# Kernel optimization log

Hardware: AMD Instinct MI355X
Metric: run time of the kernel (lower is better)

Reference implementation:

```python
import math
import jax, jax.numpy as jnp
from jax import lax

D_MODEL = 1024
BATCH = 8
SEQ = 2048
DEPTH = 4
DEC_BATCH = 2
DEC_SEQ = 8192

N_MIXERS = 3
GRID_W = 64
Q_BLOCK = 128
RMS_EPS = 1e-6
D_FF = 2816

REL_BUCKETS = 32
REL_MAX_DIST = 128
N_BIAS_HEADS = 16

MLA_HEADS = 16
MLA_Q_LORA = 512
MLA_KV_LORA = 256
MLA_NOPE = 64
MLA_ROPE = 32
MLA_V = 64
ROPE_THETA = 10000.0

DIFF_HEADS = 8
DIFF_QK = 64
DIFF_V = 2 * DIFF_QK

NA_HEADS = 16
NA_HEAD_DIM = 64
NA_KR = 8
NA_KC = 16


def rms_norm(x, g):
    xf = x.astype(jnp.float32)
    y = xf * lax.rsqrt(jnp.mean(xf * xf, axis=-1, keepdims=True) + RMS_EPS)
    return (y * g.astype(jnp.float32)).astype(x.dtype)


def swiglu(h, w_gate, w_up, w_down):
    return (jax.nn.silu(h @ w_gate) * (h @ w_up)) @ w_down


def rope(x, pos):
    half = x.shape[-1] // 2
    freqs = ROPE_THETA ** (-jnp.arange(half, dtype=jnp.float32) / half)
    ang = pos.astype(jnp.float32)[:, None] * freqs[None, :]
    cos = jnp.cos(ang)[:, None, :]
    sin = jnp.sin(ang)[:, None, :]
    x1 = x[..., :half].astype(jnp.float32)
    x2 = x[..., half:].astype(jnp.float32)
    return jnp.concatenate([x1 * cos - x2 * sin, x1 * sin + x2 * cos], axis=-1).astype(x.dtype)


def t5_bucket(rel):
    half = REL_BUCKETS // 2
    max_exact = half // 2
    n = jnp.abs(rel)
    nf = jnp.maximum(n, max_exact).astype(jnp.float32)
    big = max_exact + (jnp.log(nf / max_exact) / math.log(REL_MAX_DIST / max_exact)
                       * (half - max_exact)).astype(jnp.int32)
    big = jnp.minimum(big, half - 1)
    return jnp.where(rel > 0, half, 0) + jnp.where(n < max_exact, n, big)


def t5_bias_block(table, q_start, n_keys):
    qpos = q_start + jnp.arange(Q_BLOCK)
    kpos = jnp.arange(n_keys)
    b = t5_bucket(kpos[None, :] - qpos[:, None])
    return jnp.transpose(table[b], (2, 0, 1)).astype(jnp.float32)


def dense_attention_blocks(q, k, table, mix):
    B, N, Hm, dk = q.shape
    nb = N // Q_BLOCK
    qb = q.reshape(B, nb, Q_BLOCK, Hm, dk).transpose(1, 0, 2, 3, 4)

    def one(args):
        i, q_i = args
        s = jnp.einsum('bqhd,bkhd->bhqk', q_i, k).astype(jnp.float32)
        s = s + t5_bias_block(table, i * Q_BLOCK, N)[None]
        return mix(jax.nn.softmax(s, axis=-1))

    out = lax.map(one, (jnp.arange(nb), qb))
    return out.transpose(1, 0, 2, 3, 4).reshape(B, N, out.shape[-2], out.shape[-1])


def mla_mixer(h, w_dq, g_q, w_uq, w_dkv, g_kv, w_uk, w_uv, w_o, table):
    B, N, _ = h.shape
    pos = jnp.arange(N)
    c_q = rms_norm(h @ w_dq, g_q)
    q = (c_q @ w_uq).reshape(B, N, MLA_HEADS, MLA_NOPE + MLA_ROPE)
    q_rope = rope(q[..., MLA_NOPE:], pos)
    kv = h @ w_dkv
    c_kv = rms_norm(kv[..., :MLA_KV_LORA], g_kv)
    k_rope = rope(kv[..., MLA_KV_LORA:][:, :, None, :], pos)
    k_nope = (c_kv @ w_uk).reshape(B, N, MLA_HEADS, MLA_NOPE)
    v = (c_kv @ w_uv).reshape(B, N, MLA_HEADS, MLA_V)
    scale = (MLA_NOPE + MLA_ROPE) ** -0.5
    qf = jnp.concatenate([q[..., :MLA_NOPE], q_rope], axis=-1) * scale
    kf = jnp.concatenate([k_nope, jnp.broadcast_to(k_rope, (B, N, MLA_HEADS, MLA_ROPE))], axis=-1)

    def mix(p):
        return jnp.einsum('bhqk,bkhd->bqhd', p.astype(v.dtype), v)

    o = dense_attention_blocks(qf, kf, table, mix)
    return o.reshape(B, N, MLA_HEADS * MLA_V) @ w_o


def diff_mixer(h, w_q, w_k, w_v, lam_q1, lam_k1, lam_q2, lam_k2, g_sub, w_o, table, lam_init):
    B, N, _ = h.shape
    q = (h @ w_q).reshape(B, N, 2 * DIFF_HEADS, DIFF_QK) * (DIFF_QK ** -0.5)
    k = (h @ w_k).reshape(B, N, 2 * DIFF_HEADS, DIFF_QK)
    v = (h @ w_v).reshape(B, N, DIFF_HEADS, DIFF_V)
    lam = (jnp.exp(jnp.sum(lam_q1.astype(jnp.float32) * lam_k1.astype(jnp.float32)))
           - jnp.exp(jnp.sum(lam_q2.astype(jnp.float32) * lam_k2.astype(jnp.float32)))
           + lam_init)

    def mix(p):
        p = p.reshape(B, DIFF_HEADS, 2, Q_BLOCK, N)
        a = p[:, :, 0] - lam * p[:, :, 1]
        return jnp.einsum('bhqk,bkhd->bqhd', a.astype(v.dtype), v)

    o = dense_attention_blocks(q, k, table, mix)
    o = rms_norm(o, g_sub) * (1.0 - lam_init)
    return o.reshape(B, N, DIFF_HEADS * DIFF_V) @ w_o


def na_mixer(h, w_qkv, rpb, w_o):
    B, N, _ = h.shape
    rows = N // GRID_W
    kr = min(NA_KR, rows)
    kc = NA_KC
    qkv = (h @ w_qkv).reshape(B, rows, GRID_W, 3, NA_HEADS, NA_HEAD_DIM)
    q = qkv[:, :, :, 0] * (NA_HEAD_DIM ** -0.5)
    k = qkv[:, :, :, 1]
    v = qkv[:, :, :, 2]
    c = jnp.arange(GRID_W)
    col_idx = jnp.clip(c - kc // 2, 0, GRID_W - kc)[:, None] + jnp.arange(kc)[None, :]
    col_off = col_idx - c[:, None] + (NA_KC - 1)
    r = jnp.arange(rows)
    row_start = jnp.clip(r - kr // 2, 0, rows - kr)

    def one(args):
        r_i, rs, q_r = args
        k_blk = lax.dynamic_slice_in_dim(k, rs, kr, axis=1)
        v_blk = lax.dynamic_slice_in_dim(v, rs, kr, axis=1)
        k_g = k_blk[:, :, col_idx]
        v_g = v_blk[:, :, col_idx]
        s = jnp.einsum('bchd,bacehd->bhcae', q_r, k_g).astype(jnp.float32)
        row_off = rs + jnp.arange(kr) - r_i + (NA_KR - 1)
        bias = rpb[:, row_off[:, None, None], col_off[None, :, :]]
        s = s + jnp.transpose(bias, (0, 2, 1, 3)).astype(jnp.float32)[None]
        p = jax.nn.softmax(s.reshape(B, NA_HEADS, GRID_W, kr * kc), axis=-1)
        p = p.reshape(B, NA_HEADS, GRID_W, kr, kc)
        return jnp.einsum('bhcae,bacehd->bchd', p.astype(v.dtype), v_g)

    out = lax.map(one, (r, row_start, q.transpose(1, 0, 2, 3, 4)))
    out = out.transpose(1, 0, 2, 3, 4).reshape(B, N, NA_HEADS * NA_HEAD_DIM)
    return out @ w_o


def trunk(x, norm_g, final_g, ffn_w_gate, ffn_w_up, ffn_w_down, rel_bias_table,
          mla_w_dq, mla_g_q, mla_w_uq, mla_w_dkv, mla_g_kv, mla_w_uk, mla_w_uv, mla_w_o,
          diff_w_q, diff_w_k, diff_w_v, diff_lam_q1, diff_lam_k1, diff_lam_q2, diff_lam_k2,
          diff_g_sub, diff_w_o, na_w_qkv, na_rpb, na_w_o):
    for i in range(DEPTH):
        x = x + 0.5 * swiglu(rms_norm(x, norm_g[i, 0]), ffn_w_gate[i, 0], ffn_w_up[i, 0], ffn_w_down[i, 0])
        hn = rms_norm(x, norm_g[i, 1])
        m, j = i % N_MIXERS, i // N_MIXERS
        if m == 0:
            y = mla_mixer(hn, mla_w_dq[j], mla_g_q[j], mla_w_uq[j], mla_w_dkv[j], mla_g_kv[j],
                          mla_w_uk[j], mla_w_uv[j], mla_w_o[j], rel_bias_table)
        elif m == 1:
            lam_init = 0.8 - 0.6 * math.exp(-0.3 * i)
            y = diff_mixer(hn, diff_w_q[j], diff_w_k[j], diff_w_v[j], diff_lam_q1[j], diff_lam_k1[j],
                           diff_lam_q2[j], diff_lam_k2[j], diff_g_sub[j], diff_w_o[j],
                           rel_bias_table, lam_init)
        else:
            y = na_mixer(hn, na_w_qkv[j], na_rpb[j], na_w_o[j])
        x = x + y
        x = x + 0.5 * swiglu(rms_norm(x, norm_g[i, 2]), ffn_w_gate[i, 1], ffn_w_up[i, 1], ffn_w_down[i, 1])
    return rms_norm(x, final_g)


def setup_inputs(seed: int = 0) -> dict:
    key = jax.random.key(seed)
    ks = iter(jax.random.split(key, 40))
    n_a = len(range(0, DEPTH, N_MIXERS))
    n_b = len(range(1, DEPTH, N_MIXERS))
    n_c = len(range(2, DEPTH, N_MIXERS))
    D = D_MODEL

    def w(shape, fan_in):
        return jax.random.normal(next(ks), shape, jnp.float32) * fan_in ** -0.5

    def gain(shape):
        return 1.0 + 0.05 * jax.random.normal(next(ks), shape, jnp.float32)

    def small(shape, s):
        return s * jax.random.normal(next(ks), shape, jnp.float32)

    return {
        'x_prompt': jax.random.normal(next(ks), (BATCH, SEQ, D), jnp.float32),
        'x_sample': jax.random.normal(next(ks), (DEC_BATCH, DEC_SEQ, D), jnp.float32),
        'norm_g': gain((DEPTH, 3, D)),
        'final_g': gain((D,)),
        'ffn_w_gate': w((DEPTH, 2, D, D_FF), D),
        'ffn_w_up': w((DEPTH, 2, D, D_FF), D),
        'ffn_w_down': w((DEPTH, 2, D_FF, D), D_FF),
        'rel_bias_table': small((REL_BUCKETS, N_BIAS_HEADS), 0.5),
        'mla_w_dq': w((n_a, D, MLA_Q_LORA), D),
        'mla_g_q': gain((n_a, MLA_Q_LORA)),
        'mla_w_uq': w((n_a, MLA_Q_LORA, MLA_HEADS * (MLA_NOPE + MLA_ROPE)), MLA_Q_LORA),
        'mla_w_dkv': w((n_a, D, MLA_KV_LORA + MLA_ROPE), D),
        'mla_g_kv': gain((n_a, MLA_KV_LORA)),
        'mla_w_uk': w((n_a, MLA_KV_LORA, MLA_HEADS * MLA_NOPE), MLA_KV_LORA),
        'mla_w_uv': w((n_a, MLA_KV_LORA, MLA_HEADS * MLA_V), MLA_KV_LORA),
        'mla_w_o': w((n_a, MLA_HEADS * MLA_V, D), MLA_HEADS * MLA_V),
        'diff_w_q': w((n_b, D, 2 * DIFF_HEADS * DIFF_QK), D),
        'diff_w_k': w((n_b, D, 2 * DIFF_HEADS * DIFF_QK), D),
        'diff_w_v': w((n_b, D, DIFF_HEADS * DIFF_V), D),
        'diff_lam_q1': small((n_b, DIFF_QK), 0.1),
        'diff_lam_k1': small((n_b, DIFF_QK), 0.1),
        'diff_lam_q2': small((n_b, DIFF_QK), 0.1),
        'diff_lam_k2': small((n_b, DIFF_QK), 0.1),
        'diff_g_sub': gain((n_b, DIFF_V)),
        'diff_w_o': w((n_b, DIFF_HEADS * DIFF_V, D), DIFF_HEADS * DIFF_V),
        'na_w_qkv': w((n_c, D, 3 * NA_HEADS * NA_HEAD_DIM), D),
        'na_rpb': small((n_c, NA_HEADS, 2 * NA_KR - 1, 2 * NA_KC - 1), 0.2),
        'na_w_o': w((n_c, NA_HEADS * NA_HEAD_DIM, D), NA_HEADS * NA_HEAD_DIM),
    }


def reference(x_prompt, x_sample, norm_g, final_g, ffn_w_gate, ffn_w_up, ffn_w_down, rel_bias_table,
              mla_w_dq, mla_g_q, mla_w_uq, mla_w_dkv, mla_g_kv, mla_w_uk, mla_w_uv, mla_w_o,
              diff_w_q, diff_w_k, diff_w_v, diff_lam_q1, diff_lam_k1, diff_lam_q2, diff_lam_k2,
              diff_g_sub, diff_w_o, na_w_qkv, na_rpb, na_w_o):
    y_prompt = trunk(x_prompt, norm_g, final_g, ffn_w_gate, ffn_w_up, ffn_w_down, rel_bias_table,
                     mla_w_dq, mla_g_q, mla_w_uq, mla_w_dkv, mla_g_kv, mla_w_uk, mla_w_uv, mla_w_o,
                     diff_w_q, diff_w_k, diff_w_v, diff_lam_q1, diff_lam_k1, diff_lam_q2, diff_lam_k2,
                     diff_g_sub, diff_w_o, na_w_qkv, na_rpb, na_w_o)
    y_sample = trunk(x_sample, norm_g, final_g, ffn_w_gate, ffn_w_up, ffn_w_down, rel_bias_table,
                     mla_w_dq, mla_g_q, mla_w_uq, mla_w_dkv, mla_g_kv, mla_w_uk, mla_w_uv, mla_w_o,
                     diff_w_q, diff_w_k, diff_w_v, diff_lam_q1, diff_lam_k1, diff_lam_q2, diff_lam_k2,
                     diff_g_sub, diff_w_o, na_w_qkv, na_rpb, na_w_o)
    return (y_prompt, y_sample)
```

## Files before the change

kernel.hip:

```cpp
#include <hip/hip_runtime.h>
#include <hip/hip_cooperative_groups.h>
#include <cstdio>
#include <cstdint>
#include <cmath>
namespace cg = cooperative_groups;

#define LAS __attribute__((address_space(3)))
#define DI __device__ __forceinline__
typedef unsigned short bf16_t;
typedef short bf16x8 __attribute__((ext_vector_type(8)));
typedef short s16x4 __attribute__((ext_vector_type(4)));
typedef float f32x4 __attribute__((ext_vector_type(4)));
typedef float f32x16 __attribute__((ext_vector_type(16)));
typedef unsigned u32x4 __attribute__((ext_vector_type(4)));
typedef unsigned u32x2 __attribute__((ext_vector_type(2)));

constexpr int T = 32768, DM = 1024, FF = 2816;
constexpr float LOG2E = 1.4426950408889634f;
constexpr float EPS = 1e-6f;
constexpr size_t MiB = 1024ull * 1024ull;
constexpr size_t OFF_A = 0;
constexpr size_t OFF_BIG = 64 * MiB;
constexpr size_t OFF_W = 320 * MiB;
constexpr size_t OFF_MISC = 368 * MiB;
// ... 335 lines not shown
  } else {
#pragma unroll 8
    for (int i = 0; i < 32; ++i) { const int kk = 2 * i + (lane >> 5); scr[kk * 33 + (lane & 31)] = 0.f; }
  }
  asm volatile("s_waitcnt vmcnt(0) lgkmcnt(0)" ::: "memory"); __builtin_amdgcn_wave_barrier();
  const int c = lane & 7;
  float g[8];
#pragma unroll
  for (int e = 0; e < 8; ++e) g[e] = (gain ? gain[k0 + 8 * c + e] : 1.f) * scale;
#pragma unroll
  for (int j = 0; j < 4; ++j) {
    const int n = (lane >> 3) + 8 * j; const LAS float* s = scr + (8 * c) * 33 + n;
    u32x4 o; o.x = cvt_pk(s[0] * g[0], s[33] * g[1]); o.y = cvt_pk(s[66] * g[2], s[99] * g[3]); o.z = cvt_pk(s[132] * g[4], s[165] * g[5]); o.w = cvt_pk(s[198] * g[6], s[231] * g[7]);
    *(u32x4*)(dst + (size_t)(drow0 + n) * K + k0 + 8 * c) = o;
  }
  asm volatile("s_waitcnt lgkmcnt(0)" ::: "memory"); __builtin_amdgcn_wave_barrier();
}
DI void conv_job(const float* src, int ld, int scol0, bf16_t* dst, int K, int drow0, int nrows, const float* gain, float scale, LAS float* scr, int gw, int ngw, int lane, int rmode = 0) {
  const int nkb = K / 64, nblk = nrows / 32, items = nkb * nblk;
  for (int it = gw; it < items; it += ngw) { const int nb = it / nkb, kb = it % nkb; const bool rp = rmode == 1 ? (nb % 3 == 2) : (rmode == 2 ? nb == nblk - 1 : false);
    conv_block(src, ld, scol0 + 32 * nb, dst, K, drow0 + 32 * nb, 64 * kb, gain, scale, scr, lane, rp); }
}
DI void conv_gu(const float* wg, const float* wu, bf16_t* dst, const float* gain, LAS float* scr, int gw, int ngw, int lane) {
  const int nkb = 16, items = nkb * (5632 / 32);
  for (int it = gw; it < items; it += ngw) {
    const int nb = it / nkb, kb = it % nkb, row0 = 32 * nb, pn = row0 >> 8, wi = row0 & 255;
    const float* src = wi < 128 ? wg : wu; const int scol = pn * 128 + (wi & 127);
    conv_block(src, FF, scol, dst, 1024, row0, 64 * kb, gain, 1.f, scr, lane);
  }
}

DI void sincos_f(float a, float& s, float& c) {
  const float kq = rintf(a * 0.636619772f);
  float y = fmaf(-kq, 1.57079637e+00f, a); y = fmaf(-kq, -4.37113883e-08f, y);
  const float y2 = y * y;
  const float sp = y + y * y2 * (-1.66666667e-01f + y2 * (8.33333333e-03f + y2 * (-1.98412698e-04f + y2 * 2.75573192e-06f)));
  const float cp = 1.f + y2 * (-0.5f + y2 * (4.16666667e-02f + y2 * (-1.38888889e-03f + y2 * (2.48015873e-05f + y2 * -2.75573192e-07f))));
  const int q = ((int)kq) & 3;
  float ss = (q & 1) ? cp : sp, cc = (q & 1) ? sp : cp;
  if (q == 1) cc = -cc; else if (q == 2) { ss = -ss; cc = -cc; } else if (q == 3) ss = -ss;
  s = ss; c = cc;
}

struct ConvItem { const float* src; int ld; int scol; bf16_t* dst; int K; int drow; int k0; const float* gain; float scale; bool rp; };
DI void conv_load(const ConvItem& c, int lane, float (&tmp)[32], f32x4 (&g)[2]) {
  const int l31 = lane & 31, scl = c.rp ? (((l31 >> 3) << 2) + (l31 & 3) + (((l31 >> 2) & 1) << 4)) : l31;
  if (c.src) {
#pragma unroll
    for (int i = 0; i < 32; ++i) { const int kk = 2 * i + (lane >> 5); tmp[i] = __builtin_nontemporal_load(c.src + (size_t)(c.k0 + kk) * c.ld + c.scol + scl); }
  } else {
#pragma unroll
    for (int i = 0; i < 32; ++i) tmp[i] = 0.f;
  }
  if (c.gain) { const f32x4* gp = (const f32x4*)(c.gain + c.k0 + 8 * (lane & 7)); g[0] = gp[0]; g[1] = gp[1]; }
  else { g[0] = (f32x4){1.f, 1.f, 1.f, 1.f}; g[1] = g[0]; }
}
DI void conv_proc(const ConvItem& c, int lane, const float (&tmp)[32], const f32x4 (&g)[2], LAS float* scr) {
#pragma unroll
  for (int i = 0; i < 32; ++i) { const int kk = 2 * i + (lane >> 5); scr[kk * 33 + (lane & 31)] = tmp[i]; }
  asm volatile("s_waitcnt lgkmcnt(0)" ::: "memory"); __builtin_amdgcn_wave_barrier();
  const int cc = lane & 7; const f32x4 g0 = g[0] * c.scale, g1 = g[1] * c.scale;
#pragma unroll
  for (int j = 0; j < 4; ++j) {
    const int n = (lane >> 3) + 8 * j; const LAS float* sp = scr + (8 * cc) * 33 + n;
    u32x4 o; o.x = cvt_pk(sp[0] * g0[0], sp[33] * g0[1]); o.y = cvt_pk(sp[66] * g0[2], sp[99] * g0[3]); o.z = cvt_pk(sp[132] * g1[0], sp[165] * g1[1]); o.w = cvt_pk(sp[198] * g1[2], sp[231] * g1[3]);
    *(u32x4*)(c.dst + (size_t)(c.drow + n) * c.K + c.k0 + 8 * cc) = o;
  }
  asm volatile("s_waitcnt lgkmcnt(0)" ::: "memory"); __builtin_amdgcn_wave_barrier();
}

DI void conv_phase(KP p, int layer, LAS unsigned char* lds) {
  const int tid = opaque_tid(), wid = tid >> 6, lane = tid & 63;
  LAS float* scr = (LAS float*)(lds + wid * 8448);
  const int gw = blockIdx.x * 8 + wid, ngw = gridDim.x * 8;
  unsigned char* ws = p->ws;
  const float* ng = p->in[2] + (size_t)layer * 3 * DM;
  bf16_t* WM = (bf16_t*)(ws + OFF_W + W_MIX);
  const int mx = layer % 3, j = layer / 3;
  const float* g1 = ng + DM;
  auto decode = [&](int f, ConvItem& c) __attribute__((always_inline)) -> bool {
    int r = f; c.scale = 1.f; c.rp = false; c.gain = nullptr;
#define CJ_PLAIN(SRC, LD, SCOL0, DST, KK, DROW0, NROWS, GAIN, SCALE, RMODE) { const int nkb_ = (KK) / 64, nblk_ = (NROWS) / 32, items_ = nkb_ * nblk_; \
      if (r < items_) { const int nb_ = r % nblk_, kb_ = r / nblk_; c.src = (SRC);     c.ld = (LD); c.scol = (SCOL0) + 32 * nb_; c.dst = (DST); c.K = (KK); c.drow = (DROW0) + 32 * nb_; c.k0 = 64 * kb_; \
        c.gain = (GAIN); c.scale = (SCALE); c.rp = (RMODE) == 1 ? (nb_ % 3 == 2) : ((RMODE) == 2 ? nb_ == nblk_ - 1 : false); return true; } r -= items_; }
    for (int s2 = 0; s2 < 2; ++s2) {
      const size_t wo_ = ((size_t)layer * 2 + s2) * DM * FF;
      { const int items_ = 16 * (5632 / 32);
        if (r < items_) { const int nb_ = r % 176, kb_ = r / 176, row0 = 32 * nb_, pn_ = row0 >> 8, wi = row0 & 255;
          c.src = (wi < 128 ? p->in[4] : p->in[5]) + wo_; c.ld = FF; c.scol = pn_ * 128 + (wi & 127); c.dst = (bf16_t*)(ws + OFF_W + (s2 ? W_GU1 : W_GU0)); c.K = 1024; c.drow = row0; c.k0 = 64 * kb_;
          c.gain = ng + (s2 ? 2 * DM : 0); return true; } r -= items_; }
      CJ_PLAIN(p->in[6] + wo_, DM, 0, (bf16_t*)(ws + OFF_W + (s2 ? W_DN1 : W_DN0)), FF, 0, DM, (const float*)nullptr, 1.f, 0)
    }
    if (mx == 0) {
      bf16_t* wc_ = WM; bf16_t* wq = wc_ + 1024 * 1024; bf16_t* wkv = wq + 1536 * 512; bf16_t* wo = wkv + 2048 * 256;
      CJ_PLAIN(p->in[8] + (size_t)j * 1024 * 512, 512, 0, wc_, 1024, 0, 512, g1, 1.f, 0)
      CJ_PLAIN(p->in[11] + (size_t)j * 1024 * 288, 288, 0, wc_, 1024, 512, 288, g1, 1.f, 2)
      CJ_PLAIN((const float*)nullptr, 0, 0, wc_, 1024, 800, 224, (const float*)nullptr, 1.f, 0)
      CJ_PLAIN(p->in[10] + (size_t)j * 512 * 1536, 1536, 0, wq, 512, 0, 1536, p->in[9] + j * 512, 0.10206207261596575f * LOG2E, 1)
      CJ_PLAIN(p->in[13] + (size_t)j * 256 * 1024, 1024, 0, wkv, 256, 0, 1024, p->in[12] + j * 256, 1.f, 0)
      CJ_PLAIN(p->in[14] + (size_t)j * 256 * 1024, 1024, 0, wkv, 256, 1024, 1024, p->in[12] + j * 256, 1.f, 0)
      CJ_PLAIN(p->in[15] + (size_t)j * 1024 * 1024, 1024, 0, wo, 1024, 0, 1024, (const float*)nullptr, 1.f, 0)
    } else if (mx == 1) {
      bf16_t* wqkv = WM; bf16_t* wo = wqkv + 3072 * 1024;
      CJ_PLAIN(p->in[16], 1024, 0, wqkv, 1024, 0, 1024, g1, 0.125f * LOG2E, 0)
      CJ_PLAIN(p->in[17], 1024, 0, wqkv, 1024, 1024, 1024, g1, 1.f, 0)
      CJ_PLAIN(p->in[18], 1024, 0, wqkv, 1024, 2048, 1024, g1, 1.f, 0)
      CJ_PLAIN(p->in[24], 1024, 0, wo, 1024, 0, 1024, (const float*)nullptr, 1.f, 0)
    } else {
      bf16_t* wqkv = WM; bf16_t* wo = wqkv + 3072 * 1024;
      CJ_PLAIN(p->in[25], 3072, 0, wqkv, 1024, 0, 1024, g1, 0.125f * LOG2E, 0)
      CJ_PLAIN(p->in[25], 3072, 1024, wqkv, 1024, 1024, 2048, g1, 1.f, 0)
      CJ_PLAIN(p->in[27], 1024, 0, wo, 1024, 0, 1024, (const float*)nullptr, 1.f, 0)
    }
#undef CJ_PLAIN
    return false;
  };
  {
    ConvItem cur, nxt; float ta[32], tb[32]; f32x4 ga[2], gb[2];
    bool v = decode(gw, cur);
    if (v) conv_load(cur, lane, ta, ga);
    for (int f = gw; v;) {
      const int fn = f + ngw; const bool vn = decode(fn, nxt);
      if (vn) conv_load(nxt, lane, tb, gb);
      conv_proc(cur, lane, ta, ga, scr);
      cur = nxt;
#pragma unroll
      for (int i = 0; i < 32; ++i) ta[i] = tb[i];
      ga[0] = gb[0]; ga[1] = gb[1]; v = vn; f = fn;
    }
  }
  if (layer == 0) {
    bf16_t* XB = (bf16_t*)(ws + OFF_XR); float* P4 = (float*)(ws + OFF_P4);
    for (int row = gw; row < T; row += ngw) {
      const float* xr = row < 16384 ? p->in[0] + (size_t)row * DM : p->in[1] + (size_t)(row - 16384) * DM;
      float ss = 0.f;
#pragma unroll
      for (int q = 0; q < 4; ++q) {
        const f32x4 v = *(const f32x4*)(xr + 256 * q + 4 * lane);
        *(u32x2*)(XB + (size_t)row * DM + 256 * q + 4 * lane) = pk4(v);
        ss += (v[0] * v[0] + v[1] * v[1]) + (v[2] * v[2] + v[3] * v[3]);
      }
#pragma unroll
      for (int o = 1; o < 64; o <<= 1) ss += __shfl_xor(ss, o);
      if (lane < 4) P4[(size_t)lane * T + row] = lane == 0 ? ss : 0.f;
    }
    float* rope = (float*)(ws + OFF_ROPE);
    for (int e = blockIdx.x * 512 + tid; e < 8192 * 16; e += gridDim.x * 512) {
      const int pos = e >> 4, dd = e & 15; float s, c; sincos_f((float)pos * FREQ[dd], s, c);
      rope[e] = c; rope[8192 * 16 + e] = s;
    }
  }
}

constexpr int ATT_KB = 0, ATT_VB = 26624, ATT_LUT = 63488;
DI int crow(int reg, int h) { return (reg & 3) + 8 * (reg >> 2) + 4 * h; }

typedef float f32x2v __attribute__((ext_vector_type(2)));
constexpr float ATT_THR = 8.f;

template <int DK, int DV, int MODE>
DI void flash_pass(LAS unsigned char* lds, const bf16_t* Qw, int ldq, const bf16_t* Kb, int ldk, const bf16_t* Vseq, int c0, int kv0, int L, int ntiles,
                   int rel0, const LAS float* lut, int ka0, int ri, int rs_w, int cw, f32x16 (&O)[DV / 32], float& ltot) {
  constexpr int KSTR = DK * 2 + 16, KBUF = 64 * KSTR, VSTR = 144, VBUF = DV * VSTR, KC8 = DK / 8, NKC = 64 * KC8, KI = (NKC + 511) / 512, VI = DV * 8 / 512;
  const int tid = opaque_tid(), lane = tid & 63, r = lane & 31, hh = lane >> 5;
#define FA_BAR do { asm volatile("s_waitcnt lgkmcnt(0)" ::: "memory"); __builtin_amdgcn_s_barrier(); asm volatile("" ::: "memory"); } while (0)
  bf16x8 qf[DK / 16];
#pragma unroll
  for (int kk = 0; kk < DK / 16; ++kk) qf[kk] = *(const bf16x8*)(Qw + (size_t)r * ldq + 16 * kk + 8 * hh);
#pragma unroll
  for (int db = 0; db < DV / 32; ++db)
#pragma unroll
    for (int i = 0; i < 16; ++i) O[db][i] = 0.f;
  float mrun = -INFINITY, lsum = 0.f;
  unsigned nacolp[8];
  if (MODE == 1) {
    const int c = cw + r; int cs = c - 8; cs = cs < 0 ? 0 : (cs > 48 ? 48 : cs);
#pragma unroll
    for (int q = 0; q < 8; ++q) { unsigned wv = 0;
#pragma unroll
      for (int b4 = 0; b4 < 4; ++b4) { const int j = 4 * q + b4, kb = j >> 4, i = j & 15; const int e = 32 * kb + (i & 3) + 8 * (i >> 2) + 4 * hh; const bool valid = (e >= cs) && (e < cs + 16);
        wv |= (unsigned)(valid ? (e - c + 15) * 4 : 31 * 4) << (8 * b4); }
      nacolp[q] = wv; }
  }
  u32x4 kr[KI], vr[VI];
  int krow_[KI], kc8_[KI];
#pragma unroll
  for (int i = 0; i < KI; ++i) { const int c = tid + 512 * i; krow_[i] = c / KC8; kc8_[i] = c % KC8; }
#define FA_LOADK(t) do { _Pragma("unroll") for (int i = 0; i < KI; ++i) if (tid + 512 * i < NKC) kr[i] = *(const u32x4*)(Kb + (size_t)((t) * 64 + krow_[i]) * ldk + kc8_[i] * 8); } while (0)
#define FA_LOADV(t) do { _Pragma("unroll") for (int i = 0; i < VI; ++i) { const int c = tid + 512 * i, cg_ = c0 + (c >> 3); vr[i] = *(const u32x4*)(Vseq + (size_t)cg_ * L + ((kv0 + 64 * ((t) + cg_)) & (L - 1)) + (c & 7) * 8); } } while (0)
#define FA_STOREK(b) do { _Pragma("unroll") for (int i = 0; i < KI; ++i) if (tid + 512 * i < NKC) *(LAS u32x4*)(lds + ATT_KB + (b) * KBUF + krow_[i] * KSTR + kc8_[i] * 16) = kr[i]; } while (0)
#define FA_STOREV(b) do { _Pragma("unroll") for (int i = 0; i < VI; ++i) { const int c = tid + 512 * i; LAS unsigned char* vp_ = lds + ATT_VB + (b) * VBUF + (c >> 3) * VSTR + ((c & 7) >> 1) * 32 + (c & 1) * 8; \
    u32x2 lo_, hi_; lo_.x = vr[i].x; lo_.y = vr[i].y; hi_.x = vr[i].z; hi_.y = vr[i].w; *(LAS u32x2*)vp_ = lo_; *(LAS u32x2*)(vp_ + 16) = hi_; } } while (0)
#define FA_SCORE(dst, bvar, tt) do { float cadd_ = 0.f; if (MODE == 0) { const int d0_ = rel0 + 64 * (tt); cadd_ = (d0_ - 31 >= 91) ? cpos : ((d0_ + 63 <= -91) ? cneg : 0.f); }     \
      const float mb_ = (mrun == -INFINITY) ? 0.f : mrun; bvar = mb_; const float init_ = cadd_ - mb_;     \
      _Pragma("unroll") for (int kb = 0; kb < 2; ++kb) { bf16x8 kf_[DK / 16]; \
      _Pragma("unroll") for (int kk = 0; kk < DK / 16; ++kk) \
        kf_[kk] = *(const LAS bf16x8*)(lds + ATT_KB + ((tt) & 1) * KBUF + (32 * kb + r) * KSTR + (16 * kk + 8 * hh) * 2); \
      _Pragma("unroll") for (int i = 0; i < 16; ++i) dst[kb][i] = init_; \
      _Pragma("unroll") for (int kk = 0; kk < DK / 16; ++kk) dst[kb] = __builtin_amdgcn_mfma_f32_32x32x16_bf16(kf_[kk], qf[kk], dst[kb], 0, 0, 0); } } while (0)
  auto part1 = [&](f32x16 (&st)[2], float mbase, int t) __attribute__((always_inline)) {
    if (MODE == 0) {
      const int d0 = rel0 + 64 * t;
      if (!(d0 - 31 >= 91) && !(d0 + 63 <= -91)) {
        const LAS float* lp = lut + (d0 - r + 4 * hh + 256);
#pragma unroll
        for (int kb = 0; kb < 2; ++kb)
#pragma unroll
          for (int i = 0; i < 16; ++i) st[kb][i] += lp[32 * kb + (i & 3) + 8 * (i >> 2)];
      }
    } else {
      const int ka = ka0 + t;
      const LAS unsigned char* rp = (const LAS unsigned char*)lut + (ka - ri + 7) * 128;
#pragma unroll
      for (int q = 0; q < 8; ++q) { unsigned wv = nacolp[q]; asm volatile("" : "+v"(wv));
#pragma unroll
        for (int b4 = 0; b4 < 4; ++b4) { const int j = 4 * q + b4; st[j >> 4][j & 15] += *(const LAS float*)(rp + ((wv >> (8 * b4)) & 0xffu)); } }
    }
    float mx = fmaxf(st[0][0], st[1][0]);
#pragma unroll
    for (int i = 1; i < 16; ++i) mx = fmaxf(fmaxf(mx, st[0][i]), st[1][i]);
    mx = fmaxf(mx, __shfl_xor(mx, 32));
    const float mabs = mx + mbase;
    if (__any(mabs > mrun + ATT_THR)) {
      const float mn = fmaxf(mrun, mabs), alpha = fexp2(mrun - mn); mrun = mn; lsum *= alpha;
#pragma unroll
      for (int db = 0; db < DV / 32; ++db)
#pragma unroll
        for (int i = 0; i < 16; ++i) O[db][i] *= alpha;
    }
    const float delta = mrun - mbase;
    if (__any(delta != 0.f)) {
#pragma unroll
      for (int kb = 0; kb < 2; ++kb)
#pragma unroll
        for (int i = 0; i < 16; ++i) st[kb][i] -= delta;
    }
  };
  auto part2 = [&](f32x16 (&st)[2], int t) __attribute__((always_inline)) {
    float ps0 = 0.f, ps1 = 0.f, ps2 = 0.f, ps3 = 0.f;
#pragma unroll
    for (int kb = 0; kb < 2; ++kb)
#pragma unroll
      for (int i = 0; i < 16; i += 4) {
        const float p0 = fexp2(st[kb][i]), p1 = fexp2(st[kb][i + 1]), p2 = fexp2(st[kb][i + 2]), p3 = fexp2(st[kb][i + 3]);
        st[kb][i] = p0; st[kb][i + 1] = p1; st[kb][i + 2] = p2; st[kb][i + 3] = p3; ps0 += p0; ps1 += p1; ps2 += p2; ps3 += p3;
      }
    lsum += (ps0 + ps1) + (ps2 + ps3);
    bf16x8 pf[2][2];
#pragma unroll
    for (int kb = 0; kb < 2; ++kb)
#pragma unroll
      for (int s = 0; s < 2; ++s) { u32x4 pp; pp.x = cvt_pk(st[kb][8 * s], st[kb][8 * s + 1]); pp.y = cvt_pk(st[kb][8 * s + 2], st[kb][8 * s + 3]); pp.z = cvt_pk(st[kb][8 * s + 4], st[kb][8 * s + 5]); pp.w = cvt_pk(st[kb][8 * s + 6], st[kb][8 * s + 7]); pf[kb][s] = __builtin_bit_cast(bf16x8, pp); }
#pragma unroll
    for (int db = 0; db < DV / 32; ++db)
#pragma unroll
      for (int kb = 0; kb < 2; ++kb)
#pragma unroll
        for (int s = 0; s < 2; ++s) {
          const bf16x8 vf = *(const LAS bf16x8*)(lds + ATT_VB + (t & 1) * VBUF + (32 * db + r) * VSTR + (2 * kb + s) * 32 + hh * 16);
          O[db] = __builtin_amdgcn_mfma_f32_32x32x16_bf16(vf, pf[kb][s], O[db], 0, 0, 0);
        }
  };
#define FA_STEP(t, cur, bcur, nxt, bnxt) do { \
    FA_STOREK((t) & 1); FA_STOREV(((t) + 1) & 1); \
    FA_LOADK(((t) + 3 < ntiles) ? (t) + 3 : ntiles - 1); FA_LOADV(((t) + 2 < ntiles) ? (t) + 2 : ntiles - 1); \
    bool act_ = true; if (MODE == 1) { const int ka_ = ka0 + (t); act_ = (ka_ >= rs_w) && (ka_ < rs_w + 8); } \
    if (act_) part1(cur, bcur, (t)); \
    __builtin_amdgcn_s_setprio(1);     \
    FA_SCORE(nxt, bnxt, (t) + 1); \
    if (act_) part2(cur, (t)); \
    __builtin_amdgcn_s_setprio(0); \
    FA_BAR; } while (0)
  f32x16 stA[2], stB[2]; float baseA = 0.f, baseB = 0.f;
  {
    u32x4 kr1[KI]; const int t1_ = ntiles > 1 ? 1 : 0;
    FA_LOADK(0); FA_LOADV(0);
#pragma unroll
    for (int i = 0; i < KI; ++i) if (tid + 512 * i < NKC) kr1[i] = *(const u32x4*)(Kb + (size_t)(t1_ * 64 + krow_[i]) * ldk + kc8_[i] * 8);
    FA_STOREK(0); FA_STOREV(0);
#pragma unroll
    for (int i = 0; i < KI; ++i) if (tid + 512 * i < NKC) *(LAS u32x4*)(lds + ATT_KB + KBUF + krow_[i] * KSTR + kc8_[i] * 16) = kr1[i];
  }
  FA_LOADK(ntiles > 2 ? 2 : ntiles - 1);
  FA_LOADV(ntiles > 1 ? 1 : 0);
  FA_BAR;
  float cpos = 0.f, cneg = 0.f; if (MODE == 0) { cpos = lut[512]; cneg = lut[0]; }
  FA_SCORE(stA, baseA, 0);
  FA_BAR;
  for (int t = 0; t < ntiles; t += 2) {
    FA_STEP(t, stA, baseA, stB, baseB);
    if (t + 1 < ntiles) FA_STEP(t + 1, stB, baseB, stA, baseA);
  }
  ltot = lsum + __shfl_xor(lsum, 32);
#undef FA_LOADK
#undef FA_LOADV
#undef FA_STOREK
#undef FA_STOREV
#undef FA_SCORE
#undef FA_STEP
#undef FA_BAR
}

DI void unit_map(int idx, int nheads, int& tb, int& L, int& head, int& qb) {
  const int nS = 2 * nheads * 32;
  int g;
  if (idx < nS) { const int round = idx >> 8, blk = idx & 255; g = round * 8 + (blk & 7); qb = blk >> 3; L = 8192; const int seq = g / nheads; head = g % nheads; tb = 16384 + seq * 8192; }
  else { const int i2 = idx - nS; const int round = i2 >> 8, blk = i2 & 255; g = round * 32 + (blk & 7) * 4 + ((blk >> 3) >> 3); qb = (blk >> 3) & 7; L = 2048; const int seq = g / nheads; head = g % nheads; tb = seq * 2048; }
}
DI void t5_lut(LAS float* lut, const float* table, int head, int tid) {
  for (int e = tid; e < 513; e += 512) { const int rel = e - 256, n = rel < 0 ? -rel : rel; int b = n; if (n >= 8) { b = n >= 128 ? 15 : 8 + (31 - __clz(n * n)) - 6; if (b > 15) b = 15; }
    lut[e] = table[((rel > 0 ? 16 : 0) + b) * 16 + head] * LOG2E; }
}

DI void att_mla_phase(KP p, LAS unsigned char* lds) {
  const int tid = opaque_tid(), w = tid >> 6, lane = tid & 63, r = lane & 31, hh = lane >> 5;
  const bf16_t* Q = (const bf16_t*)(p->ws + OFF_BIG + 64 * MiB); const bf16_t* Kf = (const bf16_t*)(p->ws + OFF_BIG + 160 * MiB);
  const bf16_t* Vt = (const bf16_t*)(p->ws + OFF_A); bf16_t* Oo = (bf16_t*)(p->ws + OFF_BIG);
  LAS float* lut = (LAS float*)(lds + ATT_LUT);
  for (int idx = blockIdx.x; idx < 2048; idx += gridDim.x) {
    int tb, L, head, qb; unit_map(idx, 16, tb, L, head, qb);
    t5_lut(lut, p->in[7], head, tid);
    const int q0w = qb * 256 + 32 * w;
    f32x16 O[2]; float lt;
    flash_pass<96, 64, 0>(lds, Q + (size_t)(tb + q0w) * 1536 + head * 96, 1536, Kf + (size_t)tb * 1536 + head * 96, 1536, Vt + (size_t)tb * DM, head * 64, 0, L, L / 64,
                          -q0w, lut, 0, 0, 0, 0, O, lt);
    const float inv = 1.f / lt;
    bf16_t* op = Oo + (size_t)(tb + q0w + r) * DM + head * 64 + 4 * hh;
#pragma unroll
    for (int db = 0; db < 2; ++db)
#pragma unroll
      for (int g = 0; g < 4; ++g) { f32x4 v; v[0] = O[db][4 * g] * inv; v[1] = O[db][4 * g + 1] * inv; v[2] = O[db][4 * g + 2] * inv; v[3] = O[db][4 * g + 3] * inv; *(u32x2*)(op + 32 * db + 8 * g) = pk4(v); }
  }
}

DI void att_diff_phase(KP p, int layer, LAS unsigned char* lds) {
  const int tid = opaque_tid(), w = tid >> 6, lane = tid & 63, r = lane & 31, hh = lane >> 5;
  const bf16_t* Q = (const bf16_t*)(p->ws + OFF_BIG); const bf16_t* Kd = (const bf16_t*)(p->ws + OFF_BIG + 64 * MiB);
  const bf16_t* Vt = (const bf16_t*)(p->ws + OFF_BIG + 128 * MiB); bf16_t* Oo = (bf16_t*)(p->ws + OFF_BIG + 192 * MiB);
  LAS float* lut = (LAS float*)(lds + ATT_LUT);
  float d1 = p->in[19][lane] * p->in[20][lane], d2 = p->in[21][lane] * p->in[22][lane];
#pragma unroll
  for (int o = 1; o < 64; o <<= 1) { d1 += __shfl_xor(d1, o); d2 += __shfl_xor(d2, o); }
  const float lam_init = 0.8f - 0.6f * expf(-0.3f * (float)layer);
  const float lam = expf(d1) - expf(d2) + lam_init;
  for (int idx = blockIdx.x; idx < 1024; idx += gridDim.x) {
    int tb, L, head, qb; unit_map(idx, 8, tb, L, head, qb);
    const int q0w = qb * 256 + 32 * w;
    f32x16 O0[4]; float lt0, lt1;
    t5_lut(lut, p->in[7], 2 * head, tid);
    flash_pass<64, 128, 0>(lds, Q + (size_t)(tb + q0w) * DM + (2 * head) * 64, DM, Kd + (size_t)tb * DM + (2 * head) * 64, DM, Vt + (size_t)tb * DM, head * 128, 0, L, L / 64,
                           -q0w, lut, 0, 0, 0, 0, O0, lt0);
    float* scr0 = (float*)(p->ws + OFF_A) + ((size_t)blockIdx.x * 512 + tid) * 64;
    { const float i0 = 1.f / lt0;
#pragma unroll
      for (int db = 0; db < 4; ++db)
#pragma unroll
        for (int i = 0; i < 16; i += 4) { f32x4 v; v[0] = O0[db][i] * i0; v[1] = O0[db][i + 1] * i0; v[2] = O0[db][i + 2] * i0; v[3] = O0[db][i + 3] * i0; *(f32x4*)(scr0 + db * 16 + i) = v; } }
    t5_lut(lut, p->in[7], 2 * head + 1, tid);
    flash_pass<64, 128, 0>(lds, Q + (size_t)(tb + q0w) * DM + (2 * head + 1) * 64, DM, Kd + (size_t)tb * DM + (2 * head + 1) * 64, DM, Vt + (size_t)tb * DM, head * 128, 0, L, L / 64,
                           -q0w, lut, 0, 0, 0, 0, O0, lt1);
    const float i1 = lam / lt1;
    const float* scr1 = scr0; asm volatile("" : "+v"(scr1));
    float ss = 0.f;
#pragma unroll
    for (int db = 0; db < 4; ++db)
#pragma unroll
      for (int i = 0; i < 16; i += 4) { const f32x4 v = *(const f32x4*)(scr1 + db * 16 + i);
#pragma unroll
        for (int e = 0; e < 4; ++e) { const float a = v[e] - O0[db][i + e] * i1; O0[db][i + e] = a; ss += a * a; } }
    ss += __shfl_xor(ss, 32);
    const float sc = rsqrtf(ss * (1.f / 128.f) + EPS) * (1.f - lam_init);
    bf16_t* op = Oo + (size_t)(tb + q0w + r) * DM + head * 128 + 4 * hh;
    const float* gs = p->in[23] + 4 * hh;
#pragma unroll
    for (int db = 0; db < 4; ++db)
#pragma unroll
      for (int g = 0; g < 4; ++g) { const f32x4 gv = *(const f32x4*)(gs + 32 * db + 8 * g); f32x4 v; v[0] = O0[db][4 * g] * sc * gv[0]; v[1] = O0[db][4 * g + 1] * sc * gv[1]; v[2] = O0[db][4 * g + 2] * sc * gv[2]; v[3] = O0[db][4 * g + 3] * sc * gv[3];
        *(u32x2*)(op + 32 * db + 8 * g) = pk4(v); }
  }
}

DI void att_na_phase(KP p, LAS unsigned char* lds) {
  const int tid = opaque_tid(), w = tid >> 6, lane = tid & 63, r = lane & 31, hh = lane >> 5;
  const bf16_t* Q = (const bf16_t*)(p->ws + OFF_BIG); const bf16_t* Kd = (const bf16_t*)(p->ws + OFF_BIG + 64 * MiB);
  const bf16_t* Vt = (const bf16_t*)(p->ws + OFF_BIG + 128 * MiB); bf16_t* Oo = (bf16_t*)(p->ws + OFF_BIG + 192 * MiB);
  LAS float* lut = (LAS float*)(lds + ATT_LUT);
  for (int idx = blockIdx.x; idx < 2048; idx += gridDim.x) {
    int tb, L, head, qb; unit_map(idx, 16, tb, L, head, qb);
    if (tid < 480) { const int rw = tid >> 5, cl = tid & 31; lut[tid] = cl < 31 ? p->in[26][head * 465 + rw * 31 + cl] * LOG2E : -1e30f; }
    const int rows = L / 64, R0 = 4 * qb, ri = R0 + (w >> 1), cw = 32 * (w & 1);
    int rs_w = ri - 4; rs_w = rs_w < 0 ? 0 : (rs_w > rows - 8 ? rows - 8 : rs_w);
    int ka_lo = R0 - 4; ka_lo = ka_lo < 0 ? 0 : (ka_lo > rows - 8 ? rows - 8 : ka_lo);
    int ka_hi = R0 - 1; ka_hi = (ka_hi < 0 ? 0 : (ka_hi > rows - 8 ? rows - 8 : ka_hi)) + 7;
    const int q0w = R0 * 64 + 32 * w;
    f32x16 O[2]; float lt;
    flash_pass<64, 64, 1>(lds, Q + (size_t)(tb + q0w) * DM + head * 64, DM, Kd + (size_t)(tb + ka_lo * 64) * DM + head * 64, DM, Vt + (size_t)tb * DM, head * 64, ka_lo * 64, L,
                          ka_hi - ka_lo + 1, 0, lut, ka_lo, ri, rs_w, cw, O, lt);
    const float inv = 1.f / lt;
    bf16_t* op = Oo + (size_t)(tb + q0w + r) * DM + head * 64 + 4 * hh;
#pragma unroll
    for (int db = 0; db < 2; ++db)
#pragma unroll
      for (int g = 0; g < 4; ++g) { f32x4 v; v[0] = O[db][4 * g] * inv; v[1] = O[db][4 * g + 1] * inv; v[2] = O[db][4 * g + 2] * inv; v[3] = O[db][4 * g + 3] * inv; *(u32x2*)(op + 32 * db + 8 * g) = pk4(v); }
  }
}

DI void final_phase(KP p) {
  const int tid = opaque_tid(), wid = tid >> 6, lane = tid & 63;
  const float* P4 = (const float*)(p->ws + OFF_P4); const float* fg = p->in[3]; const bf16_t* XR = (const bf16_t*)(p->ws + OFF_XR);
  for (int row = blockIdx.x * 8 + wid; row < T; row += gridDim.x * 8) {
    const float rs = row_rstd(P4, 4, 1.f / 1024.f, row);
#pragma unroll
    for (int q = 0; q < 4; ++q) {
      const u32x2 xw = *(const u32x2*)(XR + (size_t)row * DM + 256 * q + 4 * lane);
      f32x4 v; v[0] = __uint_as_float(xw.x << 16); v[1] = __uint_as_float(xw.x & 0xffff0000u); v[2] = __uint_as_float(xw.y << 16); v[3] = __uint_as_float(xw.y & 0xffff0000u);
      const f32x4 g = *(const f32x4*)(fg + 256 * q + 4 * lane);
      *(f32x4*)(p->out + (size_t)row * DM + 256 * q + 4 * lane) = v * rs * g;
    }
  }
}

#define XB_TMO      128
#define XB_XCNT(j)  (256  + 64 * (j))
#define XB_XSUB(j)  (1280 + 64 * (j))
#define XB_XGEN(j)  (2304 + 64 * (j))
#define XB_TOP      3328
#define XB_TOPGEN   3392
#define XCD_BAR_WORDS 3456
#define XB_SPIN_CAP (1u << 18)
DI unsigned xb_ld(unsigned* p)              { return __hip_atomic_load(p, __ATOMIC_RELAXED, __HIP_MEMORY_SCOPE_AGENT); }
DI unsigned xb_add(unsigned* p, unsigned v) { return __hip_atomic_fetch_add(p, v, __ATOMIC_RELAXED, __HIP_MEMORY_SCOPE_AGENT); }
DI unsigned xb_xcc_id() { return (unsigned)__builtin_amdgcn_s_getreg((3 << 11) | 20) & 0xFu; }
#define XB_SPIN(cond, bar) do { unsigned _sp = 0; while (cond) { __builtin_amdgcn_s_sleep(1); \
    if ((++_sp & 255u) == 0u) { if (xb_ld(&(bar)[XB_TMO])) break; if (_sp > XB_SPIN_CAP) { atomicAdd(&(bar)[XB_TMO], 1u); break; } } } } while (0)
struct XcdBarrier { unsigned* bar; unsigned x; volatile LAS unsigned* st; };
DI XcdBarrier xcd_barrier_post(unsigned* bar, volatile LAS unsigned* st) {
  XcdBarrier b; b.bar = bar; b.x = xb_xcc_id(); b.st = st;
  if (threadIdx.x == 0) (void)xb_add(&bar[XB_XCNT(b.x)], 1u);
  return b;
}
DI void xcd_barrier_complete(unsigned* bar, unsigned x, unsigned& nloc, unsigned& nx) {
  const unsigned G = gridDim.x * gridDim.y * gridDim.z;
  unsigned sum, cnt, mine, sp = 0u;
  for (;;) {
    sum = 0u; cnt = 0u; mine = 0u;
#pragma unroll
    for (unsigned j = 0; j < 16; ++j) { const unsigned c = xb_ld(&bar[XB_XCNT(j)]); sum += c; cnt += (c > 0u) ? 1u : 0u; mine = (j == x) ? c : mine; }
    if (sum == G) break;
    __builtin_amdgcn_s_sleep(1);
    if ((++sp & 255u) == 0u) { if (xb_ld(&bar[XB_TMO])) break; if (sp > XB_SPIN_CAP) { atomicAdd(&bar[XB_TMO], 1u); break; } }
  }
  nloc = mine > 0u ? mine : 1u; nx = cnt > 0u ? cnt : 1u;
}
DI void xcd_barrier(const XcdBarrier& b) {
  asm volatile("s_waitcnt vmcnt(0)" ::: "memory");
  __syncthreads();
  if (threadIdx.x == 0) {
    unsigned* bar = b.bar;
    __builtin_amdgcn_s_waitcnt(0);
    unsigned nloc = b.st[0], nx = b.st[1];
    if (nloc == 0u) { xcd_barrier_complete(bar, b.x, nloc, nx); b.st[0] = nloc; b.st[1] = nx; }
    const unsigned old = xb_add(&bar[XB_XSUB(b.x)], 1u);
    const unsigned gen = old / nloc;
    if (old + 1u == (gen + 1u) * nloc) {
// ... 100 lines not shown
```

Baseline: 9.417 ms.

## Deepen flash-attention K/V LDS ring to four buffers and halve barriers

Grows the K and V shared-memory staging from double to quadruple buffering, so global loads are issued one tile further ahead. With the extra buffers, a barrier is needed only every second tile step. The T5 bias LUT is shrunk to 257 entries with clamped indexing so it fits alongside the larger LDS footprint. The cost is roughly double the LDS use per block, which may lower occupancy, plus extra clamp arithmetic in the bias add.

```diff
diff --git a/kernel.hip b/kernel.hip
--- a/kernel.hip
+++ b/kernel.hip
@@ -511,7 +511,7 @@
   }
 }
 
-constexpr int ATT_KB = 0, ATT_VB = 26624, ATT_LUT = 63488;
+constexpr int ATT_KB = 0, ATT_VB = 53248, ATT_LUT = 126976;
 DI int crow(int reg, int h) { return (reg & 3) + 8 * (reg >> 2) + 4 * h; }
 
 typedef float f32x2v __attribute__((ext_vector_type(2)));
@@ -554,18 +554,18 @@
       const float mb_ = (mrun == -INFINITY) ? 0.f : mrun; bvar = mb_; const float init_ = cadd_ - mb_;     \
       _Pragma("unroll") for (int kb = 0; kb < 2; ++kb) { bf16x8 kf_[DK / 16]; \
       _Pragma("unroll") for (int kk = 0; kk < DK / 16; ++kk) \
-        kf_[kk] = *(const LAS bf16x8*)(lds + ATT_KB + ((tt) & 1) * KBUF + (32 * kb + r) * KSTR + (16 * kk + 8 * hh) * 2); \
+        kf_[kk] = *(const LAS bf16x8*)(lds + ATT_KB + ((tt) & 3) * KBUF + (32 * kb + r) * KSTR + (16 * kk + 8 * hh) * 2); \
       _Pragma("unroll") for (int i = 0; i < 16; ++i) dst[kb][i] = init_; \
       _Pragma("unroll") for (int kk = 0; kk < DK / 16; ++kk) dst[kb] = __builtin_amdgcn_mfma_f32_32x32x16_bf16(kf_[kk], qf[kk], dst[kb], 0, 0, 0); } } while (0)
   auto part1 = [&](f32x16 (&st)[2], float mbase, int t) __attribute__((always_inline)) {
     if (MODE == 0) {
       const int d0 = rel0 + 64 * t;
       if (!(d0 - 31 >= 91) && !(d0 + 63 <= -91)) {
-        const LAS float* lp = lut + (d0 - r + 4 * hh + 256);
+        const int rb_ = d0 - r + 4 * hh + 128;
 #pragma unroll
         for (int kb = 0; kb < 2; ++kb)
 #pragma unroll
-          for (int i = 0; i < 16; ++i) st[kb][i] += lp[32 * kb + (i & 3) + 8 * (i >> 2)];
+          for (int i = 0; i < 16; ++i) { int idx = rb_ + 32 * kb + (i & 3) + 8 * (i >> 2); idx = idx < 0 ? 0 : (idx > 256 ? 256 : idx); st[kb][i] += lut[idx]; }
       }
     } else {
       const int ka = ka0 + t;
@@ -616,40 +616,45 @@
       for (int kb = 0; kb < 2; ++kb)
 #pragma unroll
         for (int s = 0; s < 2; ++s) {
-          const bf16x8 vf = *(const LAS bf16x8*)(lds + ATT_VB + (t & 1) * VBUF + (32 * db + r) * VSTR + (2 * kb + s) * 32 + hh * 16);
+          const bf16x8 vf = *(const LAS bf16x8*)(lds + ATT_VB + (t & 3) * VBUF + (32 * db + r) * VSTR + (2 * kb + s) * 32 + hh * 16);
           O[db] = __builtin_amdgcn_mfma_f32_32x32x16_bf16(vf, pf[kb][s], O[db], 0, 0, 0);
         }
   };
-#define FA_STEP(t, cur, bcur, nxt, bnxt) do { \
-    FA_STOREK((t) & 1); FA_STOREV(((t) + 1) & 1); \
-    FA_LOADK(((t) + 3 < ntiles) ? (t) + 3 : ntiles - 1); FA_LOADV(((t) + 2 < ntiles) ? (t) + 2 : ntiles - 1); \
+#define FA_STEP(t, cur, bcur, nxt, bnxt, DOBAR) do { \
+    FA_STOREK(((t) + 3) & 3); FA_STOREV(((t) + 2) & 3); \
+    FA_LOADK(((t) + 4 < ntiles) ? (t) + 4 : ntiles - 1); FA_LOADV(((t) + 3 < ntiles) ? (t) + 3 : ntiles - 1); \
     bool act_ = true; if (MODE == 1) { const int ka_ = ka0 + (t); act_ = (ka_ >= rs_w) && (ka_ < rs_w + 8); } \
     if (act_) part1(cur, bcur, (t)); \
     __builtin_amdgcn_s_setprio(1);     \
     FA_SCORE(nxt, bnxt, (t) + 1); \
     if (act_) part2(cur, (t)); \
     __builtin_amdgcn_s_setprio(0); \
-    FA_BAR; } while (0)
+    if (DOBAR) FA_BAR; } while (0)
   f32x16 stA[2], stB[2]; float baseA = 0.f, baseB = 0.f;
   {
-    u32x4 kr1[KI]; const int t1_ = ntiles > 1 ? 1 : 0;
+    u32x4 kr1[KI], kr2[KI], vr1[VI]; const int t1_ = ntiles > 1 ? 1 : 0, t2_ = ntiles > 2 ? 2 : ntiles - 1;
     FA_LOADK(0); FA_LOADV(0);
 #pragma unroll
-    for (int i = 0; i < KI; ++i) if (tid + 512 * i < NKC) kr1[i] = *(const u32x4*)(Kb + (size_t)(t1_ * 64 + krow_[i]) * ldk + kc8_[i] * 8);
+    for (int i = 0; i < KI; ++i) if (tid + 512 * i < NKC) { kr1[i] = *(const u32x4*)(Kb + (size_t)(t1_ * 64 + krow_[i]) * ldk + kc8_[i] * 8); kr2[i] = *(const u32x4*)(Kb + (size_t)(t2_ * 64 + krow_[i]) * ldk + kc8_[i] * 8); }
+#pragma unroll
+    for (int i = 0; i < VI; ++i) { const int c = tid + 512 * i, cg_ = c0 + (c >> 3); vr1[i] = *(const u32x4*)(Vseq + (size_t)cg_ * L + ((kv0 + 64 * (t1_ + cg_)) & (L - 1)) + (c & 7) * 8); }
     FA_STOREK(0); FA_STOREV(0);
 #pragma unroll
-    for (int i = 0; i < KI; ++i) if (tid + 512 * i < NKC) *(LAS u32x4*)(lds + ATT_KB + KBUF + krow_[i] * KSTR + kc8_[i] * 16) = kr1[i];
-  }
-  FA_LOADK(ntiles > 2 ? 2 : ntiles - 1);
-  FA_LOADV(ntiles > 1 ? 1 : 0);
+    for (int i = 0; i < KI; ++i) if (tid + 512 * i < NKC) { *(LAS u32x4*)(lds + ATT_KB + KBUF + krow_[i] * KSTR + kc8_[i] * 16) = kr1[i]; *(LAS u32x4*)(lds + ATT_KB + 2 * KBUF + krow_[i] * KSTR + kc8_[i] * 16) = kr2[i]; }
+#pragma unroll
+    for (int i = 0; i < VI; ++i) { const int c = tid + 512 * i; LAS unsigned char* vp_ = lds + ATT_VB + VBUF + (c >> 3) * VSTR + ((c & 7) >> 1) * 32 + (c & 1) * 8;
+      u32x2 lo_, hi_; lo_.x = vr1[i].x; lo_.y = vr1[i].y; hi_.x = vr1[i].z; hi_.y = vr1[i].w; *(LAS u32x2*)vp_ = lo_; *(LAS u32x2*)(vp_ + 16) = hi_; }
+  }
+  FA_LOADK(ntiles > 3 ? 3 : ntiles - 1);
+  FA_LOADV(ntiles > 2 ? 2 : ntiles - 1);
   FA_BAR;
-  float cpos = 0.f, cneg = 0.f; if (MODE == 0) { cpos = lut[512]; cneg = lut[0]; }
+  float cpos = 0.f, cneg = 0.f; if (MODE == 0) { cpos = lut[256]; cneg = lut[0]; }
   FA_SCORE(stA, baseA, 0);
+  for (int t = 0; t < ntiles; t += 2) {
+    FA_STEP(t, stA, baseA, stB, baseB, false);
+    if (t + 1 < ntiles) FA_STEP(t + 1, stB, baseB, stA, baseA, true);
+  }
   FA_BAR;
-  for (int t = 0; t < ntiles; t += 2) {
-    FA_STEP(t, stA, baseA, stB, baseB);
-    if (t + 1 < ntiles) FA_STEP(t + 1, stB, baseB, stA, baseA);
-  }
   ltot = lsum + __shfl_xor(lsum, 32);
 #undef FA_LOADK
 #undef FA_LOADV
@@ -667,8 +672,8 @@
   else { const int i2 = idx - nS; const int round = i2 >> 8, blk = i2 & 255; g = round * 32 + (blk & 7) * 4 + ((blk >> 3) >> 3); qb = (blk >> 3) & 7; L = 2048; const int seq = g / nheads; head = g % nheads; tb = seq * 2048; }
 }
 DI void t5_lut(LAS float* lut, const float* table, int head, int tid) {
-  for (int e = tid; e < 513; e += 512) { const int rel = e - 256, n = rel < 0 ? -rel : rel; int b = n; if (n >= 8) { b = n >= 128 ? 15 : 8 + (31 - __clz(n * n)) - 6; if (b > 15) b = 15; }
-    lut[e] = table[((rel > 0 ? 16 : 0) + b) * 16 + head] * LOG2E; }
+  if (tid < 257) { const int rel = tid - 128, n = rel < 0 ? -rel : rel; int b = n; if (n >= 8) { b = 8 + (31 - __clz(n * n)) - 6; if (b > 15) b = 15; }
+    lut[tid] = table[((rel > 0 ? 16 : 0) + b) * 16 + head] * LOG2E; }
 }
 
 DI void att_mla_phase(KP p, LAS unsigned char* lds) {
```

Measured after the change: 9.137 ms. -3.0%, faster.
